# Performance work log

Measured on AMD Instinct MI355X. Metric: run time of the kernel, lower is better.

Reference implementation:

```python
import jax, jax.numpy as jnp
from jax import lax
import numpy as np

D_MODEL = 1024
BATCH = 8
SEQ = 2048
DEPTH = 1

MEM_LEN = 256
HEAD_DIM = 64
NSA_HEADS = 16
NSA_KV_GROUPS = 4
NSA_HPG = NSA_HEADS // NSA_KV_GROUPS
CMP_LEN = 32
CMP_STRIDE = 16
CMP_HIDDEN = 256
SEL_BLOCK = 64
SEL_TOPK = 8
WINDOW = 512
Q_BLOCK = 128
ROPE_THETA = 500000.0
ROPE_DIM = HEAD_DIM // 4
RNN_WIDTH = D_MODEL
RNN_BLOCKS = 16
RNN_BLOCK_DIM = RNN_WIDTH // RNN_BLOCKS
CONV_WIDTH = 4
RGLRU_C = 8.0
XATTN_HEADS = 4
XATTN_WIDTH = XATTN_HEADS * HEAD_DIM
D_FF = 4 * D_MODEL
N_BRANCHES = 3
RMS_EPS = 1e-6

NSA_Q = NSA_HEADS * HEAD_DIM
NSA_KV = NSA_KV_GROUPS * HEAD_DIM
NSA_GATES = NSA_HEADS * 3
IN_WIDTHS = (NSA_Q, NSA_KV, NSA_KV, NSA_KV, NSA_KV, NSA_KV, NSA_KV, NSA_GATES,
             RNN_WIDTH, RNN_WIDTH, XATTN_WIDTH, N_BRANCHES * D_MODEL)
D_IN = sum(IN_WIDTHS)


def rms_norm(x, g):
    xf = x.astype(jnp.float32)
    y = xf * lax.rsqrt(jnp.mean(xf * xf, axis=-1, keepdims=True) + RMS_EPS)
    return (y * g.astype(jnp.float32)).astype(x.dtype)


def masked_softmax(s, mask):
    s = jnp.where(mask, s.astype(jnp.float32), -jnp.inf)
    m = jnp.max(s, axis=-1, keepdims=True)
    m = jnp.where(jnp.isfinite(m), m, 0.0)
    e = jnp.exp(s - m)
    return e / jnp.maximum(jnp.sum(e, axis=-1, keepdims=True), 1e-30)


def rope_tables(pos):
    inv = 1.0 / (ROPE_THETA ** (jnp.arange(0, ROPE_DIM, 2, dtype=jnp.float32) / ROPE_DIM))
    ang = pos.astype(jnp.float32)[:, None] * inv[None, :]
    return jnp.cos(ang), jnp.sin(ang)


def apply_partial_rope(x, cos, sin):
    half = ROPE_DIM // 2
    xf = x.astype(jnp.float32)
    x1 = xf[..., :half]
    x2 = xf[..., half:ROPE_DIM]
    out = jnp.concatenate([x1 * cos - x2 * sin, x2 * cos + x1 * sin, xf[..., ROPE_DIM:]], axis=-1)
    return out.astype(x.dtype)


def cmp_to_sel_weights(n_cmp, n_sel):
    c0 = np.arange(n_cmp)[:, None] * CMP_STRIDE
    s0 = np.arange(n_sel)[None, :] * SEL_BLOCK
    ov = np.clip(np.minimum(c0 + CMP_LEN, s0 + SEL_BLOCK) - np.maximum(c0, s0), 0, None)
    return (ov / CMP_LEN).astype(np.float32)


def compress_blocks(kv, pos_emb, w1, w2):
    B, G, S, hd = kv.shape
    n_cmp = (S - CMP_LEN) // CMP_STRIDE + 1
    idx = jnp.arange(n_cmp)[:, None] * CMP_STRIDE + jnp.arange(CMP_LEN)[None, :]
    blocks = kv[:, :, idx, :] + pos_emb
    flat = blocks.reshape(B, G, n_cmp, CMP_LEN * hd)
    return jax.nn.gelu(flat @ w1) @ w2


def nsa_mixer(q, k_c, v_c, k_s, v_s, k_w, v_w, gates):
    B, G, Hg, S, hd = q.shape
    n_cmp = k_c.shape[2]
    n_sel = S // SEL_BLOCK
    n_top = min(SEL_TOPK, n_sel)
    nq = S // Q_BLOCK
    scale = HEAD_DIM ** -0.5
    c2s = jnp.asarray(cmp_to_sel_weights(n_cmp, n_sel))
    cmp_end = jnp.arange(n_cmp) * CMP_STRIDE + (CMP_LEN - 1)
    ks_blocks = k_s.reshape(B, G, n_sel, SEL_BLOCK, hd)
    vs_blocks = v_s.reshape(B, G, n_sel, SEL_BLOCK, hd)
    kw_pad = jnp.pad(k_w, ((0, 0), (0, 0), (WINDOW, 0), (0, 0)))
    vw_pad = jnp.pad(v_w, ((0, 0), (0, 0), (WINDOW, 0), (0, 0)))
    bi = jnp.arange(B)[:, None, None, None]
    gi = jnp.arange(G)[None, :, None, None]
    blk_ids = jnp.arange(n_sel)

    def block(args):
        i, q_b, g_b = args
        t = i * Q_BLOCK + jnp.arange(Q_BLOCK)
        s_c = jnp.einsum('bghqd,bgnd->bghqn', q_b, k_c) * scale
        p_c = masked_softmax(s_c, cmp_end[None, :] <= t[:, None])
        o_c = jnp.einsum('bghqn,bgnd->bghqd', p_c.astype(q_b.dtype), v_c)
        imp = jnp.einsum('bghqn,ns->bgqs', p_c, c2s)
        cur = (t // SEL_BLOCK)[:, None]
        forced = (blk_ids == 0) | (blk_ids == cur) | (blk_ids == cur - 1)
        future = blk_ids * SEL_BLOCK > t[:, None]
        imp = jnp.where(forced, jnp.inf, jnp.where(future, -jnp.inf, imp))
        _, idx = lax.top_k(imp, n_top)
        k_g = ks_blocks[bi, gi, idx]
        v_g = vs_blocks[bi, gi, idx]
        key_pos = (idx[..., None] * SEL_BLOCK + jnp.arange(SEL_BLOCK)).reshape(B, G, 1, Q_BLOCK, n_top * SEL_BLOCK)
        s_s = jnp.einsum('bghqd,bgqkld->bghqkl', q_b, k_g).reshape(B, G, Hg, Q_BLOCK, n_top * SEL_BLOCK) * scale
        p_s = masked_softmax(s_s, key_pos <= t[:, None])
        o_s = jnp.einsum('bghqkl,bgqkld->bghqd',
                         p_s.astype(q_b.dtype).reshape(B, G, Hg, Q_BLOCK, n_top, SEL_BLOCK), v_g)
        start = i * Q_BLOCK
        k_b = lax.dynamic_slice_in_dim(kw_pad, start, Q_BLOCK + WINDOW, axis=2)
        v_b = lax.dynamic_slice_in_dim(vw_pad, start, Q_BLOCK + WINDOW, axis=2)
        w_pos = start - WINDOW + jnp.arange(Q_BLOCK + WINDOW)
        mask_w = (w_pos[None, :] <= t[:, None]) & (w_pos[None, :] > t[:, None] - WINDOW)
        s_w = jnp.einsum('bghqd,bgkd->bghqk', q_b, k_b) * scale
        p_w = masked_softmax(s_w, mask_w)
        o_w = jnp.einsum('bghqk,bgkd->bghqd', p_w.astype(q_b.dtype), v_b)
        return g_b[..., 0:1] * o_c + g_b[..., 1:2] * o_s + g_b[..., 2:3] * o_w

    q_blocks = jnp.moveaxis(q.reshape(B, G, Hg, nq, Q_BLOCK, hd), 3, 0)
    g_blocks = jnp.moveaxis(gates.reshape(B, G, Hg, nq, Q_BLOCK, 3), 3, 0)
    out = lax.map(block, (jnp.arange(nq), q_blocks, g_blocks))
    out = jnp.moveaxis(out, 0, 3).reshape(B, G, Hg, S, hd)
    return out.transpose(0, 3, 1, 2, 4).reshape(B, S, G * Hg * hd)


def causal_depthwise_conv(x, w, b):
    S = x.shape[1]
    xp = jnp.pad(x, ((0, 0), (CONV_WIDTH - 1, 0), (0, 0)))
    y = b
    for k in range(CONV_WIDTH):
        y = y + xp[:, k:k + S, :] * w[k]
    return y


def rg_lru(xr, w_a, b_a, w_i, b_i, lam):
    B, S, C = xr.shape
    xb = xr.reshape(B, S, RNN_BLOCKS, RNN_BLOCK_DIM)
    r = jax.nn.sigmoid(jnp.einsum('bsnk,nkj->bsnj', xb, w_a).reshape(B, S, C) + b_a)
    gi = jax.nn.sigmoid(jnp.einsum('bsnk,nkj->bsnj', xb, w_i).reshape(B, S, C) + b_i)
    log_a = -RGLRU_C * r.astype(jnp.float32) * jax.nn.softplus(-lam.astype(jnp.float32))
    a = jnp.exp(log_a)
    mult = jnp.sqrt(-jnp.expm1(2.0 * log_a))
    u = mult * (gi * xr).astype(jnp.float32)

    def combine(c1, c2):
        a1, b1 = c1
        a2, b2 = c2
        return a1 * a2, a2 * b1 + b2

    _, h = lax.associative_scan(combine, (a, u), axis=1)
    return h.astype(xr.dtype)


def cross_attention(q_x, mem, g_mem, w_mem_kv, w_xo):
    B, S, _ = q_x.shape
    M = mem.shape[1]
    q = q_x.reshape(B, S, XATTN_HEADS, HEAD_DIM)
    kv = (rms_norm(mem, g_mem) @ w_mem_kv).reshape(B, M, 2, XATTN_HEADS, HEAD_DIM)
    s = jnp.einsum('bshd,bmhd->bhsm', q, kv[:, :, 0]) * (HEAD_DIM ** -0.5)
    p = jax.nn.softmax(s.astype(jnp.float32), axis=-1).astype(q.dtype)
    o = jnp.einsum('bhsm,bmhd->bshd', p, kv[:, :, 1]).reshape(B, S, XATTN_WIDTH)
    return o @ w_xo


def setup_inputs(seed: int = 0) -> dict:
    key = jax.random.key(seed)
    ks = jax.random.split(key, 32)
    L = DEPTH

    def nrm(k, shape, fan_in):
        return jax.random.normal(k, shape, jnp.float32) * (fan_in ** -0.5)

    def gain(k, shape):
        return 1.0 + 0.02 * jax.random.normal(k, shape, jnp.float32)

    def small(k, shape):
        return 0.02 * jax.random.normal(k, shape, jnp.float32)

    u = jax.random.uniform(ks[20], (L, RNN_WIDTH), jnp.float32, 0.9, 0.999) ** (1.0 / RGLRU_C)
    rg_lambda = jnp.log(u) - jnp.log1p(-u)
    return {
        "x": jax.random.normal(ks[0], (BATCH, SEQ, D_MODEL), jnp.float32),
        "mem": jax.random.normal(ks[1], (BATCH, MEM_LEN, D_MODEL), jnp.float32),
        "g_mix": gain(ks[2], (L, D_MODEL)),
        "w_in": nrm(ks[3], (L, D_MODEL, D_IN), D_MODEL),
        "cmp_pos_k": small(ks[4], (L, CMP_LEN, HEAD_DIM)),
        "cmp_pos_v": small(ks[5], (L, CMP_LEN, HEAD_DIM)),
        "w_cmp_k1": nrm(ks[6], (L, CMP_LEN * HEAD_DIM, CMP_HIDDEN), CMP_LEN * HEAD_DIM),
        "w_cmp_k2": nrm(ks[7], (L, CMP_HIDDEN, HEAD_DIM), CMP_HIDDEN),
        "w_cmp_v1": nrm(ks[8], (L, CMP_LEN * HEAD_DIM, CMP_HIDDEN), CMP_LEN * HEAD_DIM),
        "w_cmp_v2": nrm(ks[9], (L, CMP_HIDDEN, HEAD_DIM), CMP_HIDDEN),
        "conv_w": nrm(ks[10], (L, CONV_WIDTH, RNN_WIDTH), CONV_WIDTH),
        "conv_b": small(ks[11], (L, RNN_WIDTH)),
        "w_rg_a": nrm(ks[12], (L, RNN_BLOCKS, RNN_BLOCK_DIM, RNN_BLOCK_DIM), RNN_BLOCK_DIM),
        "b_rg_a": small(ks[13], (L, RNN_WIDTH)),
        "w_rg_i": nrm(ks[14], (L, RNN_BLOCKS, RNN_BLOCK_DIM, RNN_BLOCK_DIM), RNN_BLOCK_DIM),
        "b_rg_i": small(ks[15], (L, RNN_WIDTH)),
        "rg_lambda": rg_lambda,
        "g_mem": gain(ks[16], (L, D_MODEL)),
        "w_mem_kv": nrm(ks[17], (L, D_MODEL, 2 * XATTN_WIDTH), D_MODEL),
        "w_xo": nrm(ks[18], (L, XATTN_WIDTH, D_MODEL), XATTN_WIDTH),
        "w_o": nrm(ks[19], (L, D_MODEL, D_MODEL), D_MODEL),
        "g_mlp": gain(ks[21], (L, D_MODEL)),
        "w_up": nrm(ks[22], (L, D_MODEL, D_FF), D_MODEL),
        "w_down": nrm(ks[23], (L, D_FF, D_MODEL), D_FF),
        "g_final": gain(ks[24], (D_MODEL,)),
    }


def reference(x, mem, g_mix, w_in, cmp_pos_k, cmp_pos_v, w_cmp_k1, w_cmp_k2, w_cmp_v1, w_cmp_v2,
              conv_w, conv_b, w_rg_a, b_rg_a, w_rg_i, b_rg_i, rg_lambda, g_mem, w_mem_kv, w_xo,
              w_o, g_mlp, w_up, w_down, g_final):
    B, S, D = x.shape
    G, Hg, hd = NSA_KV_GROUPS, NSA_HPG, HEAD_DIM
    offsets = np.cumsum(IN_WIDTHS)[:-1].tolist()
    cos, sin = rope_tables(jnp.arange(S))
    n_cmp = (S - CMP_LEN) // CMP_STRIDE + 1
    cos_c, sin_c = rope_tables(jnp.arange(n_cmp) * CMP_STRIDE + (CMP_LEN - 1))

    def to_groups(t):
        return t.reshape(B, S, G, hd).transpose(0, 2, 1, 3)

    h = x
    for l in range(DEPTH):
        u = rms_norm(h, g_mix[l])
        z = u @ w_in[l]
        (q_n, kc_raw, vc_raw, k_s, v_s, k_w, v_w, nsa_g,
         x_rnn, g_rnn, q_x, merge_g) = jnp.split(z, offsets, axis=-1)

        q = q_n.reshape(B, S, G, Hg, hd).transpose(0, 2, 3, 1, 4)
        q = apply_partial_rope(q, cos, sin)
        k_s = apply_partial_rope(to_groups(k_s), cos, sin)
        k_w = apply_partial_rope(to_groups(k_w), cos, sin)
        k_c = compress_blocks(to_groups(kc_raw), cmp_pos_k[l], w_cmp_k1[l], w_cmp_k2[l])
        k_c = apply_partial_rope(k_c, cos_c, sin_c)
        v_c = compress_blocks(to_groups(vc_raw), cmp_pos_v[l], w_cmp_v1[l], w_cmp_v2[l])
# ... rest of the reference not shown
```

## Files before the change

kernel.hip:

```cpp
#include <hip/hip_runtime.h>
#include <hip/hip_cooperative_groups.h>
#include <cstdint>
#include <cstdio>
namespace cg = cooperative_groups;

#ifndef MULTI
#define MULTI 0
#endif

typedef unsigned short bf16_t;
typedef short bf16x8 __attribute__((ext_vector_type(8)));
typedef float f32x4 __attribute__((ext_vector_type(4)));
typedef __bf16 bfv2 __attribute__((ext_vector_type(2)));
typedef float f32x2 __attribute__((ext_vector_type(2)));
typedef unsigned u32x4 __attribute__((ext_vector_type(4)));
typedef unsigned u32x2 __attribute__((ext_vector_type(2)));
#define DEV __device__ __forceinline__
DEV int opaque_tid() { int t = threadIdx.x & 255; asm volatile("" : "+v"(t)); return t; }
DEV int opaque_tid512() { int t = threadIdx.x; asm volatile("" : "+v"(t)); return t; }
#define MFMA16(a, b, c) __builtin_amdgcn_mfma_f32_16x16x32_bf16((a), (b), (c), 0, 0, 0)

constexpr int T = 16384, S = 2048;
constexpr int ZW = 4480;
constexpr int C_Q = 0, C_KC = 1024, C_VC = 1280, C_KS = 1536, C_KW = 1792, C_XR = 2048, C_GR = 3072, C_QX = 4096, C_G = 4352;
// ... 591 lines not shown
            if ((tid & 3) == ct) {
#pragma unroll
                for (int e = 0; e < 16; ++e) sXf[lt * 17 + e] = xv[e];
            }
            u32x4 o0 = {pk2(xv[0], xv[1]), pk2(xv[2], xv[3]), pk2(xv[4], xv[5]), pk2(xv[6], xv[7])};
            u32x4 o1 = {pk2(xv[8], xv[9]), pk2(xv[10], xv[11]), pk2(xv[12], xv[13]), pk2(xv[14], xv[15])};
            *(u32x4*)(sX + lt * 72 + cg) = o0;
            *(u32x4*)(sX + lt * 72 + cg + 8) = o1;
        }
        __syncthreads();
        f32x4 R = (f32x4){0.f, 0.f, 0.f, 0.f}, I = (f32x4){0.f, 0.f, 0.f, 0.f};
#pragma unroll
        for (int ks = 0; ks < 2; ++ks) {
            const bf16x8 af = *(const bf16x8*)(sX + (16 * w + fr) * 72 + 32 * ks + 8 * fq);
            R = MFMA16(af, wa[ks], R); I = MFMA16(af, wi[ks], I);
        }
        if (chunk + 1 < 32) {
            *(u32x4*)(rawn + (lt + 3) * 72 + cg) = xm0; *(u32x4*)(rawn + (lt + 3) * 72 + cg + 8) = xm1;
            if (tid < 12) { *(u32x4*)(rawn + lt * 72 + cg) = xh0; *(u32x4*)(rawn + lt * 72 + cg + 8) = xh1; }
        }
        float hl[4], pc[4];
        float h = 0.f, pcum = 1.f;
#pragma unroll
        for (int j = 0; j < 4; ++j) {
            const float xcv = sXf[(16 * w + 4 * fq + j) * 17 + fr];
            const float rg = sigm(R[j] + ba), gi = sigm(I[j] + bi);
            const float la = rg * cl;
            const float a_ = __expf(la);
            const float mult = sqrtf(fmaxf(1.f - a_ * a_, 0.f));
            const float u = mult * gi * xcv;
            h = a_ * h + u; pcum *= a_;
            hl[j] = h; pc[j] = pcum;
        }
        float A = pcum, H = h;
        float A1 = __shfl_up(A, 16), H1 = __shfl_up(H, 16);
        if (fq >= 1) { H = A * H1 + H; A = A * A1; }
        float A2 = __shfl_up(A, 32), H2 = __shfl_up(H, 32);
        if (fq >= 2) { H = A * H2 + H; A = A * A2; }
        float Ax = __shfl_up(A, 16), Hx = __shfl_up(H, 16);
        const float Ae = fq == 0 ? 1.f : Ax, He = fq == 0 ? 0.f : Hx;
        if (fq == 3) { sSum[w * 16 + fr] = A; sSum[64 + w * 16 + fr] = H; }
        __syncthreads();
        if (chunk + 2 < 32) {
            const u32x4* xp = (const u32x4*)(xbase + (size_t)(tc + 128 + lt) * ZW); xm0 = xp[0]; xm1 = xp[1];
            if (tid < 12) { const u32x4* hp = (const u32x4*)(xbase + (size_t)(tc + 125 + lt) * ZW); xh0 = hp[0]; xh1 = hp[1]; }
        }
        float cin = carry, mycin = 0.f;
#pragma unroll
        for (int ww = 0; ww < 4; ++ww) {
            if (ww == w) mycin = cin;
            cin = sSum[ww * 16 + fr] * cin + sSum[64 + ww * 16 + fr];
        }
        carry = cin;
        const float sq = Ae * mycin + He;
#pragma unroll
        for (int j = 0; j < 4; ++j) {
            const float hfin = hl[j] + pc[j] * sq;
            const size_t grow = (size_t)(b * S + tc + 16 * w + 4 * fq + j);
            bf16_t* op = dry ? ((bf16_t*)(P.ws + W_YX) + grow * 1024 + n * 64 + 16 * ct + fr) : (ZA + grow * ZW + C_GR + n * 64 + 16 * ct + fr);
            *op = f2bf(gelu_t(bf2f(gv[j])) * hfin);
        }
    }
}

constexpr float EXPC = 0.125f * 1.4426950408889634f;
struct AttnAcc { f32x4 o[4][2]; float m[2], l[2]; };
DEV void attn_init(AttnAcc& a) {
#pragma unroll
    for (int d = 0; d < 4; ++d)
#pragma unroll
        for (int q = 0; q < 2; ++q) a.o[d][q] = (f32x4){0.f, 0.f, 0.f, 0.f};
    a.m[0] = a.m[1] = -INFINITY; a.l[0] = a.l[1] = 0.f;
}
DEV bf16x8 mk8(unsigned a, unsigned b, unsigned c, unsigned d) { u32x4 u = {a, b, c, d}; return __builtin_bit_cast(bf16x8, u); }

template <class MF>
DEV void attn_step(const bf16_t* sK, const bf16_t* sVt, int vstride, const bf16x8 (&qf)[2][2], AttnAcc& st, const MF& mf, int fr, int fq) {
    f32x4 s[4][2];
#pragma unroll
    for (int kt = 0; kt < 4; ++kt) {
        s[kt][0] = (f32x4){0.f, 0.f, 0.f, 0.f}; s[kt][1] = (f32x4){0.f, 0.f, 0.f, 0.f};
#pragma unroll
        for (int ks = 0; ks < 2; ++ks) {
            const bf16x8 kf = *(const bf16x8*)(sK + (16 * kt + fr) * 72 + 32 * ks + 8 * fq);
            s[kt][0] = MFMA16(kf, qf[0][ks], s[kt][0]);
            s[kt][1] = MFMA16(kf, qf[1][ks], s[kt][1]);
        }
    }
#pragma unroll
    for (int qt = 0; qt < 2; ++qt) {
        float mx = -INFINITY;
#pragma unroll
        for (int kt = 0; kt < 4; ++kt)
#pragma unroll
            for (int j = 0; j < 4; ++j) {
                const float v = mf(qt, 16 * kt + 4 * fq + j) ? s[kt][qt][j] : -INFINITY;
                s[kt][qt][j] = v; mx = fmaxf(mx, v);
            }
        mx = fmaxf(mx, __shfl_xor(mx, 16)); mx = fmaxf(mx, __shfl_xor(mx, 32));
        const float mn = fmaxf(st.m[qt], mx);
        float alpha = 1.f, msub = 0.f;
        if (mn != -INFINITY) { alpha = __builtin_amdgcn_exp2f((st.m[qt] - mn) * EXPC); msub = mn; }
        st.m[qt] = mn;
        float ps = 0.f;
#pragma unroll
        for (int kt = 0; kt < 4; ++kt)
#pragma unroll
            for (int j = 0; j < 4; ++j) { const float p = __builtin_amdgcn_exp2f((s[kt][qt][j] - msub) * EXPC); s[kt][qt][j] = p; ps += p; }
        st.l[qt] = st.l[qt] * alpha + ps;
#pragma unroll
        for (int dt = 0; dt < 4; ++dt) st.o[dt][qt] *= alpha;
    }
#pragma unroll
    for (int ks = 0; ks < 2; ++ks) {
        bf16x8 pf[2];
#pragma unroll
        for (int qt = 0; qt < 2; ++qt)
            pf[qt] = mk8(pk2(s[2 * ks][qt][0], s[2 * ks][qt][1]), pk2(s[2 * ks][qt][2], s[2 * ks][qt][3]),
                         pk2(s[2 * ks + 1][qt][0], s[2 * ks + 1][qt][1]), pk2(s[2 * ks + 1][qt][2], s[2 * ks + 1][qt][3]));
#pragma unroll
        for (int dt = 0; dt < 4; ++dt) {
            const u32x2 v0 = *(const u32x2*)(sVt + (16 * dt + fr) * vstride + 32 * ks + 4 * fq);
            const u32x2 v1 = *(const u32x2*)(sVt + (16 * dt + fr) * vstride + 32 * ks + 16 + 4 * fq);
            const bf16x8 vf = mk8(v0.x, v0.y, v1.x, v1.y);
            st.o[dt][0] = MFMA16(vf, pf[0], st.o[dt][0]);
            st.o[dt][1] = MFMA16(vf, pf[1], st.o[dt][1]);
        }
    }
}
DEV void attn_step_fast(const bf16_t* sK, const bf16_t* sVt, const bf16x8 (&qf)[2][2], AttnAcc& st, const float (&bitoff)[2], int fr, int fq) {
    f32x4 s[4][2];
#pragma unroll
    for (int kt = 0; kt < 4; ++kt) {
        s[kt][0] = (f32x4){0.f, 0.f, 0.f, 0.f}; s[kt][1] = (f32x4){0.f, 0.f, 0.f, 0.f};
#pragma unroll
        for (int ks = 0; ks < 2; ++ks) {
            const bf16x8 kf = *(const bf16x8*)(sK + (16 * kt + fr) * 72 + 32 * ks + 8 * fq);
            s[kt][0] = MFMA16(kf, qf[0][ks], s[kt][0]);
            s[kt][1] = MFMA16(kf, qf[1][ks], s[kt][1]);
        }
    }
#pragma unroll
    for (int qt = 0; qt < 2; ++qt) {
        float mx = fmaxf(fmaxf(s[0][qt][0], s[0][qt][1]), fmaxf(s[0][qt][2], s[0][qt][3]));
#pragma unroll
        for (int kt = 1; kt < 4; ++kt) mx = fmaxf(mx, fmaxf(fmaxf(s[kt][qt][0], s[kt][qt][1]), fmaxf(s[kt][qt][2], s[kt][qt][3])));
        mx = fmaxf(mx, __shfl_xor(mx, 16)); mx = fmaxf(mx, __shfl_xor(mx, 32));
        const float mn = fmaxf(st.m[qt], mx);
        const float alpha = __builtin_amdgcn_exp2f((st.m[qt] - mn) * EXPC);
        st.m[qt] = mn;
        const float off = bitoff[qt] - mn * EXPC;
        float ps = 0.f;
#pragma unroll
        for (int kt = 0; kt < 4; ++kt)
#pragma unroll
            for (int j = 0; j < 4; ++j) { const float p = __builtin_amdgcn_exp2f(fmaf(s[kt][qt][j], EXPC, off)); s[kt][qt][j] = p; ps += p; }
        st.l[qt] = st.l[qt] * alpha + ps;
#pragma unroll
        for (int dt = 0; dt < 4; ++dt) st.o[dt][qt] *= alpha;
    }
#pragma unroll
    for (int ks = 0; ks < 2; ++ks) {
        bf16x8 pf[2];
#pragma unroll
        for (int qt = 0; qt < 2; ++qt)
            pf[qt] = mk8(pk2(s[2 * ks][qt][0], s[2 * ks][qt][1]), pk2(s[2 * ks][qt][2], s[2 * ks][qt][3]),
                         pk2(s[2 * ks + 1][qt][0], s[2 * ks + 1][qt][1]), pk2(s[2 * ks + 1][qt][2], s[2 * ks + 1][qt][3]));
#pragma unroll
        for (int dt = 0; dt < 4; ++dt) {
            const u32x2 v0 = *(const u32x2*)(sVt + (16 * dt + fr) * 72 + 32 * ks + 4 * fq);
            const u32x2 v1 = *(const u32x2*)(sVt + (16 * dt + fr) * 72 + 32 * ks + 16 + 4 * fq);
            const bf16x8 vf = mk8(v0.x, v0.y, v1.x, v1.y);
            st.o[dt][0] = MFMA16(vf, pf[0], st.o[dt][0]);
            st.o[dt][1] = MFMA16(vf, pf[1], st.o[dt][1]);
        }
    }
}
DEV void attn_fold_out(bf16_t* const (&op)[2], const AttnAcc& st, const float (&gate)[2]) {
#pragma unroll
    for (int qt = 0; qt < 2; ++qt) {
        float l = st.l[qt];
        l += __shfl_xor(l, 16); l += __shfl_xor(l, 32);
        const float sc = gate[qt] * __builtin_amdgcn_rcpf(fmaxf(l, 1e-30f));
#pragma unroll
        for (int dt = 0; dt < 4; ++dt) {
            const uint2 pv = *(const uint2*)(op[qt] + 16 * dt);
            f32x4 r = st.o[dt][qt] * sc;
            r[0] += lo_f(pv.x); r[1] += hi_f(pv.x); r[2] += lo_f(pv.y); r[3] += hi_f(pv.y);
            *(uint2*)(op[qt] + 16 * dt) = make_uint2(pk2(r[0], r[1]), pk2(r[2], r[3]));
        }
    }
}
DEV void attn_fold(f32x4 (&tot)[4][2], const AttnAcc& st, const float (&gate)[2]) {
#pragma unroll
    for (int qt = 0; qt < 2; ++qt) {
        float l = st.l[qt];
        l += __shfl_xor(l, 16); l += __shfl_xor(l, 32);
        const float sc = gate[qt] * __builtin_amdgcn_rcpf(fmaxf(l, 1e-30f));
#pragma unroll
        for (int dt = 0; dt < 4; ++dt) tot[dt][qt] += st.o[dt][qt] * sc;
    }
}
DEV void ld64(u32x4 (&r)[2], const bf16_t* src, size_t sstride, int tid) {
#pragma unroll
    for (int i = 0; i < 2; ++i) { const int c = tid + 256 * i; r[i] = *(const u32x4*)(src + (size_t)(c >> 3) * sstride + (c & 7) * 8); }
}
DEV void st64(bf16_t* dst, const u32x4 (&r)[2], int tid) {
#pragma unroll
    for (int i = 0; i < 2; ++i) { const int c = tid + 256 * i; *(u32x4*)(dst + (c >> 3) * 72 + (c & 7) * 8) = r[i]; }
}

#define OUTP(QT) ((dry ? (bf16_t*)(P.ws + W_YX) + (size_t)(b * S + tq[QT]) * 1024 : ZA + (size_t)(b * S + tq[QT]) * ZW + C_Q) + head * 64 + 4 * fq)
#define LOAD_GATE(G2, BR) float G2[2]; { G2[0] = bf2f(ZA[(size_t)(b * S + tq[0]) * ZW + C_G + head * 3 + (BR)]); G2[1] = bf2f(ZA[(size_t)(b * S + tq[1]) * ZW + C_G + head * 3 + (BR)]); }
struct MaskAll { DEV bool operator()(int, int) const { return true; } };
struct MaskSel { unsigned bit[2]; int t[2]; int k0; DEV bool operator()(int qt, int kk) const { return bit[qt] && (k0 + kk <= t[qt]); } };
struct MaskWin { int t[2]; int k0; DEV bool operator()(int qt, int kk) const { const int k = k0 + kk; return k <= t[qt] && k > t[qt] - 512; } };

DEV void xattn_job(const Params& P, int job, char* smem, bool dry) {
    char* aux = (char*)P.out;
    bf16_t* ZA = (bf16_t*)(P.ws + W_ZA);
    const int qb = job & 15, h = (job >> 4) & 3, b = job >> 6;
    bf16_t* sK = (bf16_t*)smem;
    bf16_t* sVt = sK + 64 * 72;
    const int tid = opaque_tid(), w = tid >> 6, lane = tid & 63, fr = lane & 15, fq = lane >> 4;
    const int t0 = qb * 128 + w * 32;
    bf16x8 qf[2][2];
#pragma unroll
    for (int qt = 0; qt < 2; ++qt)
#pragma unroll
        for (int ks = 0; ks < 2; ++ks) qf[qt][ks] = *(const bf16x8*)(ZA + (size_t)(b * S + t0 + 16 * qt + fr) * ZW + C_QX + h * 64 + 32 * ks + 8 * fq);
    const bf16_t* MK = (const bf16_t*)(aux + O_MEMK) + (size_t)(b * 4 + h) * 256 * 64;
    const bf16_t* MVT = (const bf16_t*)(aux + O_MEMVT) + (size_t)(b * 4 + h) * 64 * 256;
    AttnAcc st; attn_init(st);
    u32x4 rk[2], rv[2];
    ld64(rk, MK, 64, tid); ld64(rv, MVT, 256, tid);
#pragma unroll 1
    for (int jb = 0; jb < 4; ++jb) {
        __syncthreads();
        st64(sK, rk, tid); st64(sVt, rv, tid);
        __syncthreads();
        if (jb + 1 < 4) { ld64(rk, MK + (size_t)(jb + 1) * 64 * 64, 64, tid); ld64(rv, MVT + (jb + 1) * 64, 256, tid); }
        __builtin_amdgcn_sched_barrier(0);
        { const float z2[2] = {0.f, 0.f}; attn_step_fast(sK, sVt, qf, st, z2, fr, fq); }
    }
    f32x4 tot[4][2];
#pragma unroll
    for (int dt = 0; dt < 4; ++dt) { tot[dt][0] = (f32x4){0.f, 0.f, 0.f, 0.f}; tot[dt][1] = (f32x4){0.f, 0.f, 0.f, 0.f}; }
    const float one[2] = {1.f, 1.f};
    attn_fold(tot, st, one);
#pragma unroll
    for (int qt = 0; qt < 2; ++qt)
#pragma unroll
        for (int dt = 0; dt < 4; ++dt)
            *(uint2*)((dry ? (bf16_t*)(P.ws + W_Y) + (size_t)(b * S + t0 + 16 * qt + fr) * 1024 : ZA + (size_t)(b * S + t0 + 16 * qt + fr) * ZW + C_QX) + h * 64 + 16 * dt + 4 * fq) =
                make_uint2(pk2(tot[dt][qt][0], tot[dt][qt][1]), pk2(tot[dt][qt][2], tot[dt][qt][3]));
}

DEV void nsa_job(const Params& P, int job, char* smem, bool dry) {
    char* aux = (char*)P.out;
    bf16_t* ZA = (bf16_t*)(P.ws + W_ZA);
    const int bg = job & 31, qb = 63 - (job >> 5), b = bg >> 2, g = bg & 3, t0 = qb * 32;
    bf16_t* sK = (bf16_t*)smem;
    bf16_t* sVt = (bf16_t*)(smem + 18432);
    float* sImp = (float*)(smem + 18432 + 17408);
    unsigned* sSel = (unsigned*)(smem + 18432 + 17408 + 16384);
    const int tid = opaque_tid(), w = tid >> 6, lane = tid & 63, fr = lane & 15, fq = lane >> 4;
    const int head = g * 4 + w;
    int tq[2];
    bf16x8 qf[2][2];
#pragma unroll
    for (int qt = 0; qt < 2; ++qt) {
        tq[qt] = t0 + 16 * qt + fr;
        const bf16_t* rowp = ZA + (size_t)(b * S + tq[qt]) * ZW;
#pragma unroll
        for (int ks = 0; ks < 2; ++ks) qf[qt][ks] = *(const bf16x8*)(rowp + C_Q + head * 64 + 32 * ks + 8 * fq);
    }
    f32x4 tot[4][2];
#pragma unroll
    for (int dt = 0; dt < 4; ++dt) { tot[dt][0] = (f32x4){0.f, 0.f, 0.f, 0.f}; tot[dt][1] = (f32x4){0.f, 0.f, 0.f, 0.f}; }

    {
        const bf16_t* KC = (const bf16_t*)(aux + O_KC) + (size_t)bg * 128 * 64;
        const bf16_t* VCT = (const bf16_t*)(aux + O_VCT) + (size_t)bg * 64 * 128;
        __syncthreads();
#pragma unroll
        for (int i = 0; i < 4; ++i) {
            const int c = tid + 256 * i;
            { const int r = c >> 3, k = (c & 7) * 8; *(u32x4*)(sK + r * 72 + k) = *(const u32x4*)(KC + r * 64 + k); }
            { const int r = c >> 4, k = (c & 15) * 8; *(u32x4*)(sVt + r * 136 + k) = *(const u32x4*)(VCT + r * 128 + k); }
        }
        __syncthreads();
#pragma unroll
        for (int qt = 0; qt < 2; ++qt) {
            const float g0 = bf2f(ZA[(size_t)(b * S + tq[qt]) * ZW + C_G + head * 3 + 0]);
            f32x4 s[8];
#pragma unroll
            for (int kt = 0; kt < 8; ++kt) {
                s[kt] = (f32x4){0.f, 0.f, 0.f, 0.f};
#pragma unroll
                for (int ks = 0; ks < 2; ++ks) {
                    const bf16x8 kf = *(const bf16x8*)(sK + (16 * kt + fr) * 72 + 32 * ks + 8 * fq);
                    s[kt] = MFMA16(kf, qf[qt][ks], s[kt]);
                }
            }
            float mx = -INFINITY;
#pragma unroll
            for (int kt = 0; kt < 8; ++kt)
#pragma unroll
                for (int j = 0; j < 4; ++j) {
                    const int n = 16 * kt + 4 * fq + j;
                    const float v = (n < NCMP && 16 * n + 31 <= tq[qt]) ? s[kt][j] : -INFINITY;
                    s[kt][j] = v; mx = fmaxf(mx, v);
                }
            mx = fmaxf(mx, __shfl_xor(mx, 16)); mx = fmaxf(mx, __shfl_xor(mx, 32));
            const float msub = (mx == -INFINITY) ? 0.f : mx;
            float ps = 0.f;
#pragma unroll
            for (int kt = 0; kt < 8; ++kt)
#pragma unroll
                for (int j = 0; j < 4; ++j) { const float p = __builtin_amdgcn_exp2f((s[kt][j] - msub) * EXPC); s[kt][j] = p; ps += p; }
            ps += __shfl_xor(ps, 16); ps += __shfl_xor(ps, 32);
            const float inv = __builtin_amdgcn_rcpf(fmaxf(ps, 1e-30f));
            float bprev = 0.f;
#pragma unroll
            for (int kt = 0; kt < 8; ++kt) {
                s[kt] *= inv;
                const float a = s[kt][0] + s[kt][1] + s[kt][2] + 0.5f * s[kt][3];
                const float bq = 0.5f * s[kt][3];
                const float x = __shfl(bq, (lane + 48) & 63);
                const float y = __shfl(bprev, (lane + 48) & 63);
                sImp[(w * 32 + 16 * qt + fr) * 32 + 4 * kt + fq] = a + (fq > 0 ? x : y);
                bprev = bq;
            }
#pragma unroll
            for (int ks = 0; ks < 4; ++ks) {
                const f32x4 pa = s[2 * ks] * g0, pb = s[2 * ks + 1] * g0;
                const bf16x8 pf = mk8(pk2(pa[0], pa[1]), pk2(pa[2], pa[3]), pk2(pb[0], pb[1]), pk2(pb[2], pb[3]));
#pragma unroll
                for (int dt = 0; dt < 4; ++dt) {
                    const u32x2 v0 = *(const u32x2*)(sVt + (16 * dt + fr) * 136 + 32 * ks + 4 * fq);
                    const u32x2 v1 = *(const u32x2*)(sVt + (16 * dt + fr) * 136 + 32 * ks + 16 + 4 * fq);
                    tot[dt][qt] = MFMA16(mk8(v0.x, v0.y, v1.x, v1.y), pf, tot[dt][qt]);
                }
            }
            __builtin_amdgcn_sched_barrier(0);
        }
    }
#pragma unroll
    for (int qt = 0; qt < 2; ++qt) {
        bf16_t* op = (dry ? (bf16_t*)(P.ws + W_YX) + (size_t)(b * S + tq[qt]) * 1024 : ZA + (size_t)(b * S + tq[qt]) * ZW + C_Q) + head * 64 + 4 * fq;
#pragma unroll
        for (int dt = 0; dt < 4; ++dt) *(uint2*)(op + 16 * dt) = pk4(tot[dt][qt]);
    }
    __syncthreads();
    {
        float myv[4];
#pragma unroll
        for (int i = 0; i < 4; ++i) {
            const int pidx = tid + 256 * i, q = pidx >> 5, m = pidx & 31;
            const int t = t0 + q, cur = t >> 6;
            const float sum = ((sImp[(0 * 32 + q) * 32 + m] + sImp[(1 * 32 + q) * 32 + m]) + sImp[(2 * 32 + q) * 32 + m]) + sImp[(3 * 32 + q) * 32 + m];
            const bool forced = (m == 0) || (m == cur) || (m == cur - 1);
            const bool future = m * 64 > t;
            myv[i] = forced ? INFINITY : (future ? -INFINITY : sum);
        }
        if (tid == 0) sSel[32] = 0u;
        __syncthreads();
#pragma unroll
        for (int i = 0; i < 4; ++i) { const int pidx = tid + 256 * i; sImp[pidx] = myv[i]; }
        __syncthreads();
        unsigned wun = 0u;
#pragma unroll
        for (int i = 0; i < 4; ++i) {
            const int pidx = tid + 256 * i, q = pidx >> 5, m = pidx & 31;
            const float v = myv[i];
            int rank = 0;
#pragma unroll
            for (int m2 = 0; m2 < 32; ++m2) {
                const float o = sImp[q * 32 + m2];
                rank += (o > v || (o == v && m2 < m)) ? 1 : 0;
            }
            const bool selb = (rank < 8) && (v > -INFINITY);
            const unsigned long long bal = __ballot(selb);
            const unsigned mk = (unsigned)(bal >> (32 * (lane >> 5)));
            if ((lane & 31) == 0) sSel[q] = mk;
            wun |= (unsigned)bal | (unsigned)(bal >> 32);
        }
        if (lane == 0) atomicOr(&sSel[32], wun);
    }
    __syncthreads();
    __shared__ unsigned s_xuni[2];
    if (tid == 0) s_xuni[threadIdx.x >> 8] = sSel[32];
    __syncthreads();
    const unsigned uni = s_xuni[0] | s_xuni[1];
    const int jmax = (t0 + 31) >> 6;
    {
        AttnAcc st; attn_init(st);
        const bf16_t* Kb = ZA + (size_t)(b * S) * ZW + C_KS + g * 64;
        const bf16_t* Vb = (const bf16_t*)(P.ws + W_VST) + (size_t)bg * 64 * S;
        unsigned rem = uni & ((2u << jmax) - 1u);
        u32x4 rk[2], rv[2];
        if (rem) { const int j0 = __builtin_ctz(rem); ld64(rk, Kb + (size_t)(j0 * 64) * ZW, ZW, tid); ld64(rv, Vb + j0 * 64, S, tid); }
#pragma unroll 1
        while (rem) {
            const int jb = __builtin_ctz(rem);
            rem &= rem - 1u;
            __syncthreads();
            st64(sK, rk, tid); st64(sVt, rv, tid);
            __syncthreads();
            if (rem) { const int jn = __builtin_ctz(rem); ld64(rk, Kb + (size_t)(jn * 64) * ZW, ZW, tid); ld64(rv, Vb + jn * 64, S, tid); }
            __builtin_amdgcn_sched_barrier(0);
            if (jb * 64 + 63 <= t0) {
                const float bo[2] = {((sSel[fr] >> jb) & 1u) ? 0.f : -INFINITY, ((sSel[16 + fr] >> jb) & 1u) ? 0.f : -INFINITY};
                attn_step_fast(sK, sVt, qf, st, bo, fr, fq);
            } else {
                MaskSel mf; mf.bit[0] = (sSel[fr] >> jb) & 1u; mf.bit[1] = (sSel[16 + fr] >> jb) & 1u; mf.t[0] = tq[0]; mf.t[1] = tq[1]; mf.k0 = jb * 64;
                attn_step(sK, sVt, 72, qf, st, mf, fr, fq);
            }
        }
        { LOAD_GATE(g1, 1) bf16_t* const op2[2] = {OUTP(0), OUTP(1)}; attn_fold_out(op2, st, g1); }
    }
    {
        AttnAcc st; attn_init(st);
        const bf16_t* Kb = ZA + (size_t)(b * S) * ZW + C_KW + g * 64;
        const bf16_t* Vb = (const bf16_t*)(P.ws + W_VWT) + (size_t)bg * 64 * S;
#pragma unroll
        for (int qt = 0; qt < 2; ++qt) {
            const int npad = 511 - tq[qt];
            if (npad > 0) { st.m[qt] = 0.f; st.l[qt] = (fq == 0) ? (float)npad : 0.f; }
        }
        int jlo = t0 - 511; jlo = jlo < 0 ? 0 : (jlo >> 6);
        u32x4 rk[2], rv[2];
        ld64(rk, Kb + (size_t)(jlo * 64) * ZW, ZW, tid); ld64(rv, Vb + jlo * 64, S, tid);
#pragma unroll 1
        for (int jb = jlo; jb <= jmax; ++jb) {
            __syncthreads();
            st64(sK, rk, tid); st64(sVt, rv, tid);
            __syncthreads();
            if (jb < jmax) { ld64(rk, Kb + (size_t)((jb + 1) * 64) * ZW, ZW, tid); ld64(rv, Vb + (jb + 1) * 64, S, tid); }
            __builtin_amdgcn_sched_barrier(0);
            if (jb * 64 + 63 <= t0 && jb * 64 > t0 + 31 - 512) {
                const float z2[2] = {0.f, 0.f};
                attn_step_fast(sK, sVt, qf, st, z2, fr, fq);
            } else {
                MaskWin mf; mf.t[0] = tq[0]; mf.t[1] = tq[1]; mf.k0 = jb * 64;
                attn_step(sK, sVt, 72, qf, st, mf, fr, fq);
            }
        }
        { LOAD_GATE(g2, 2) bf16_t* const op2[2] = {OUTP(0), OUTP(1)}; attn_fold_out(op2, st, g2); }
    }
}


#define XB_TMO      128
#define XB_XCNT(j)  (256  + 64 * (j))
#define XB_XSUB(j)  (1280 + 64 * (j))
#define XB_XGEN(j)  (2304 + 64 * (j))
#define XB_TOP      3328
#define XB_TOPGEN   3392
#define XCD_BAR_WORDS 3456
#define XB_SPIN_CAP (1u << 18)
#define LAS __attribute__((address_space(3)))
DEV unsigned xb_ld(unsigned* p) { return __hip_atomic_load(p, __ATOMIC_RELAXED, __HIP_MEMORY_SCOPE_AGENT); }
DEV unsigned xb_add(unsigned* p, unsigned v) { return __hip_atomic_fetch_add(p, v, __ATOMIC_RELAXED, __HIP_MEMORY_SCOPE_AGENT); }
DEV unsigned xb_xcc_id() { return (unsigned)__builtin_amdgcn_s_getreg((3 << 11) | 20) & 0xFu; }
#define XB_SPIN(cond, bar) do { unsigned _sp = 0; while (cond) { __builtin_amdgcn_s_sleep(1); \
    if ((++_sp & 255u) == 0u) { if (xb_ld(&(bar)[XB_TMO])) break; if (_sp > XB_SPIN_CAP) { atomicAdd(&(bar)[XB_TMO], 1u); break; } } } } while (0)
struct XcdBarrier { unsigned* bar; unsigned x; volatile LAS unsigned* st; };
DEV XcdBarrier xcd_barrier_post(unsigned* bar, volatile LAS unsigned* st) {
    XcdBarrier b; b.bar = bar; b.x = xb_xcc_id(); b.st = st;
    if (threadIdx.x == 0) (void)xb_add(&bar[XB_XCNT(b.x)], 1u);
    return b;
}
DEV void xcd_barrier_complete(unsigned* bar, unsigned x, unsigned& nloc, unsigned& nx) {
    const unsigned G = gridDim.x * gridDim.y * gridDim.z;
    unsigned sum, cnt, mine, sp = 0u;
    for (;;) {
        sum = 0u; cnt = 0u; mine = 0u;
#pragma unroll
        for (unsigned j = 0; j < 16; ++j) { const unsigned c = xb_ld(&bar[XB_XCNT(j)]); sum += c; cnt += (c > 0u) ? 1u : 0u; mine = (j == x) ? c : mine; }
        if (sum == G) break;
        __builtin_amdgcn_s_sleep(1);
        if ((++sp & 255u) == 0u) { if (xb_ld(&bar[XB_TMO])) break; if (sp > XB_SPIN_CAP) { atomicAdd(&bar[XB_TMO], 1u); break; } }
    }
    nloc = mine > 0u ? mine : 1u; nx = cnt > 0u ? cnt : 1u;
}
DEV void xcd_barrier(const XcdBarrier& b) {
    asm volatile("s_waitcnt vmcnt(0)" ::: "memory");
    __syncthreads();
    if (threadIdx.x == 0) {
        unsigned* bar = b.bar;
        __builtin_amdgcn_s_waitcnt(0);
        unsigned nloc = b.st[0], nx = b.st[1];
        if (nloc == 0u) { xcd_barrier_complete(bar, b.x, nloc, nx); b.st[0] = nloc; b.st[1] = nx; }
        const unsigned old = xb_add(&bar[XB_XSUB(b.x)], 1u);
        const unsigned gen = old / nloc;
        if (old + 1u == (gen + 1u) * nloc) {
            __builtin_amdgcn_fence(__ATOMIC_RELEASE, "agent");
            asm volatile("s_waitcnt vmcnt(0)" ::: "memory");
            const unsigned og = xb_add(&bar[XB_TOP], 1u);
            const unsigned tg = og / nx;
            if (og + 1u == (tg + 1u) * nx) xb_add(&bar[XB_TOPGEN], 1u);
            else XB_SPIN(xb_ld(&bar[XB_TOPGEN]) == tg, bar);
            __builtin_amdgcn_fence(__ATOMIC_ACQUIRE, "agent");
            xb_add(&bar[XB_XGEN(b.x)], 1u);
            asm volatile("s_waitcnt vmcnt(0)" ::: "memory");
        } else {
            XB_SPIN(xb_ld(&bar[XB_XGEN(b.x)]) == gen, bar);
            __builtin_amdgcn_fence(__ATOMIC_ACQUIRE, "agent");
            asm volatile("s_waitcnt vmcnt(0)" ::: "memory");
        }
    }
    __syncthreads();
}
constexpr size_t W_BAR = 252 * MiB;

constexpr int HALF_SMEM = 56320;
constexpr int SMEM_BYTES = 131072;

extern __shared__ __attribute__((aligned(16))) char dyn_smem[];
#define RUN_PG8(EPI_T, EPI_OBJ, A_, LDA_, BT_, LDB_, M_, N_, K_) { pg8::Gemm g_; g_.A = (A_); g_.Bt = (BT_); g_.M = (M_); g_.N = (N_); g_.K = (K_); g_.lda = (LDA_); g_.ldb = (LDB_); \
        pg8::StaticOrder so_; so_.init((M_), (N_), (int)gridDim.x, (int)blockIdx.x); __syncthreads(); \
        pg8::gemm_phase<EPI_T, pg8::StaticOrder, true, true>((PG8_LAS unsigned char*)dyn_smem, g_, so_, (EPI_OBJ)); __syncthreads(); }

template <int PH, bool DRY = false>
DEV void run_phase(const Params& P, char* smem) {
    const int nb = gridDim.x, bid = blockIdx.x, sub = opaque_tid512() >> 8;
    char* hsm = smem + sub * HALF_SMEM;
    char* aux = (char*)P.out;
// ... 119 lines not shown
```

Before: 1.256 ms.

## Remap NSA waves to query rows, double-buffer KV tiles, skip unselected halves

Reassigns the NSA attention mapping so each wave covers 8 query rows across all 4 heads of a KV group, rather than one head over 32 rows. Each selected 64-key block is then shared by queries whose selection bits are correlated, and a wave-wide ballot skips the half-tile (or whole tile) when no lane selected the block. Importance scores are reduced across heads with shuffles before the store, removing the 4-way sum in shared memory. K tiles now use an 80-element LDS stride and K/V tiles are double-buffered, dropping one barrier per iteration. The cost is extra LDS use and a more complex control flow.

```diff
diff --git a/kernel.hip b/kernel.hip
--- a/kernel.hip
+++ b/kernel.hip
@@ -697,7 +697,7 @@
         s[kt][0] = (f32x4){0.f, 0.f, 0.f, 0.f}; s[kt][1] = (f32x4){0.f, 0.f, 0.f, 0.f};
 #pragma unroll
         for (int ks = 0; ks < 2; ++ks) {
-            const bf16x8 kf = *(const bf16x8*)(sK + (16 * kt + fr) * 72 + 32 * ks + 8 * fq);
+            const bf16x8 kf = *(const bf16x8*)(sK + (16 * kt + fr) * 80 + 32 * ks + 8 * fq);
             s[kt][0] = MFMA16(kf, qf[0][ks], s[kt][0]);
             s[kt][1] = MFMA16(kf, qf[1][ks], s[kt][1]);
         }
@@ -750,7 +750,7 @@
         s[kt][0] = (f32x4){0.f, 0.f, 0.f, 0.f}; s[kt][1] = (f32x4){0.f, 0.f, 0.f, 0.f};
 #pragma unroll
         for (int ks = 0; ks < 2; ++ks) {
-            const bf16x8 kf = *(const bf16x8*)(sK + (16 * kt + fr) * 72 + 32 * ks + 8 * fq);
+            const bf16x8 kf = *(const bf16x8*)(sK + (16 * kt + fr) * 80 + 32 * ks + 8 * fq);
             s[kt][0] = MFMA16(kf, qf[0][ks], s[kt][0]);
             s[kt][1] = MFMA16(kf, qf[1][ks], s[kt][1]);
         }
@@ -791,6 +791,45 @@
         }
     }
 }
+template <int QT>
+DEV void attn_half_fast(const bf16_t* sK, const bf16_t* sVt, const bf16x8 (&qf)[2][2], AttnAcc& st, float bitoff, int fr, int fq) {
+    f32x4 s[4];
+#pragma unroll
+    for (int kt = 0; kt < 4; ++kt) {
+        s[kt] = (f32x4){0.f, 0.f, 0.f, 0.f};
+#pragma unroll
+        for (int ks = 0; ks < 2; ++ks) {
+            const bf16x8 kf = *(const bf16x8*)(sK + (16 * kt + fr) * 80 + 32 * ks + 8 * fq);
+            s[kt] = MFMA16(kf, qf[QT][ks], s[kt]);
+        }
+    }
+    float mx = fmaxf(fmaxf(s[0][0], s[0][1]), fmaxf(s[0][2], s[0][3]));
+#pragma unroll
+    for (int kt = 1; kt < 4; ++kt) mx = fmaxf(mx, fmaxf(fmaxf(s[kt][0], s[kt][1]), fmaxf(s[kt][2], s[kt][3])));
+    mx = fmaxf(mx, __shfl_xor(mx, 16)); mx = fmaxf(mx, __shfl_xor(mx, 32));
+    const float mn = fmaxf(st.m[QT], mx);
+    const float alpha = __builtin_amdgcn_exp2f((st.m[QT] - mn) * EXPC);
+    st.m[QT] = mn;
+    const float off = bitoff - mn * EXPC;
+    float ps = 0.f;
+#pragma unroll
+    for (int kt = 0; kt < 4; ++kt)
+#pragma unroll
+        for (int j = 0; j < 4; ++j) { const float p = __builtin_amdgcn_exp2f(fmaf(s[kt][j], EXPC, off)); s[kt][j] = p; ps += p; }
+    st.l[QT] = st.l[QT] * alpha + ps;
+#pragma unroll
+    for (int dt = 0; dt < 4; ++dt) st.o[dt][QT] *= alpha;
+#pragma unroll
+    for (int ks = 0; ks < 2; ++ks) {
+        const bf16x8 pf = mk8(pk2(s[2 * ks][0], s[2 * ks][1]), pk2(s[2 * ks][2], s[2 * ks][3]), pk2(s[2 * ks + 1][0], s[2 * ks + 1][1]), pk2(s[2 * ks + 1][2], s[2 * ks + 1][3]));
+#pragma unroll
+        for (int dt = 0; dt < 4; ++dt) {
+            const u32x2 v0 = *(const u32x2*)(sVt + (16 * dt + fr) * 72 + 32 * ks + 4 * fq);
+            const u32x2 v1 = *(const u32x2*)(sVt + (16 * dt + fr) * 72 + 32 * ks + 16 + 4 * fq);
+            st.o[dt][QT] = MFMA16(mk8(v0.x, v0.y, v1.x, v1.y), pf, st.o[dt][QT]);
+        }
+    }
+}
 DEV void attn_fold_out(bf16_t* const (&op)[2], const AttnAcc& st, const float (&gate)[2]) {
 #pragma unroll
     for (int qt = 0; qt < 2; ++qt) {
@@ -820,9 +859,9 @@
 #pragma unroll
     for (int i = 0; i < 2; ++i) { const int c = tid + 256 * i; r[i] = *(const u32x4*)(src + (size_t)(c >> 3) * sstride + (c & 7) * 8); }
 }
-DEV void st64(bf16_t* dst, const u32x4 (&r)[2], int tid) {
-#pragma unroll
-    for (int i = 0; i < 2; ++i) { const int c = tid + 256 * i; *(u32x4*)(dst + (c >> 3) * 72 + (c & 7) * 8) = r[i]; }
+DEV void st64(bf16_t* dst, const u32x4 (&r)[2], int tid, int stride) {
+#pragma unroll
+    for (int i = 0; i < 2; ++i) { const int c = tid + 256 * i; *(u32x4*)(dst + (c >> 3) * stride + (c & 7) * 8) = r[i]; }
 }
 
 #define OUTP(QT) ((dry ? (bf16_t*)(P.ws + W_YX) + (size_t)(b * S + tq[QT]) * 1024 : ZA + (size_t)(b * S + tq[QT]) * ZW + C_Q) + head * 64 + 4 * fq)
@@ -836,7 +875,7 @@
     bf16_t* ZA = (bf16_t*)(P.ws + W_ZA);
     const int qb = job & 15, h = (job >> 4) & 3, b = job >> 6;
     bf16_t* sK = (bf16_t*)smem;
-    bf16_t* sVt = sK + 64 * 72;
+    bf16_t* sVt = sK + 64 * 80;
     const int tid = opaque_tid(), w = tid >> 6, lane = tid & 63, fr = lane & 15, fq = lane >> 4;
     const int t0 = qb * 128 + w * 32;
     bf16x8 qf[2][2];
@@ -852,7 +891,7 @@
 #pragma unroll 1
     for (int jb = 0; jb < 4; ++jb) {
         __syncthreads();
-        st64(sK, rk, tid); st64(sVt, rv, tid);
+        st64(sK, rk, tid, 80); st64(sVt, rv, tid, 72);
         __syncthreads();
         if (jb + 1 < 4) { ld64(rk, MK + (size_t)(jb + 1) * 64 * 64, 64, tid); ld64(rv, MVT + (jb + 1) * 64, 256, tid); }
         __builtin_amdgcn_sched_barrier(0);
@@ -876,16 +915,18 @@
     bf16_t* ZA = (bf16_t*)(P.ws + W_ZA);
     const int bg = job & 31, qb = 63 - (job >> 5), b = bg >> 2, g = bg & 3, t0 = qb * 32;
     bf16_t* sK = (bf16_t*)smem;
-    bf16_t* sVt = (bf16_t*)(smem + 18432);
-    float* sImp = (float*)(smem + 18432 + 17408);
-    unsigned* sSel = (unsigned*)(smem + 18432 + 17408 + 16384);
+    bf16_t* sVt = (bf16_t*)(smem + 20480);
+    float* sImp = (float*)(smem + 38912);
+    unsigned* sSel = (unsigned*)(smem + 38912 + 4096);
+    constexpr int KVBUF = 9728;
     const int tid = opaque_tid(), w = tid >> 6, lane = tid & 63, fr = lane & 15, fq = lane >> 4;
-    const int head = g * 4 + w;
+    const int head = g * 4 + (fr & 3);
+    const int qi0 = 8 * w + (fr >> 2);
     int tq[2];
     bf16x8 qf[2][2];
 #pragma unroll
     for (int qt = 0; qt < 2; ++qt) {
-        tq[qt] = t0 + 16 * qt + fr;
+        tq[qt] = t0 + qi0 + 4 * qt;
         const bf16_t* rowp = ZA + (size_t)(b * S + tq[qt]) * ZW;
 #pragma unroll
         for (int ks = 0; ks < 2; ++ks) qf[qt][ks] = *(const bf16x8*)(rowp + C_Q + head * 64 + 32 * ks + 8 * fq);
@@ -901,7 +942,7 @@
 #pragma unroll
         for (int i = 0; i < 4; ++i) {
             const int c = tid + 256 * i;
-            { const int r = c >> 3, k = (c & 7) * 8; *(u32x4*)(sK + r * 72 + k) = *(const u32x4*)(KC + r * 64 + k); }
+            { const int r = c >> 3, k = (c & 7) * 8; *(u32x4*)(sK + r * 80 + k) = *(const u32x4*)(KC + r * 64 + k); }
             { const int r = c >> 4, k = (c & 15) * 8; *(u32x4*)(sVt + r * 136 + k) = *(const u32x4*)(VCT + r * 128 + k); }
         }
         __syncthreads();
@@ -914,7 +955,7 @@
                 s[kt] = (f32x4){0.f, 0.f, 0.f, 0.f};
 #pragma unroll
                 for (int ks = 0; ks < 2; ++ks) {
-                    const bf16x8 kf = *(const bf16x8*)(sK + (16 * kt + fr) * 72 + 32 * ks + 8 * fq);
+                    const bf16x8 kf = *(const bf16x8*)(sK + (16 * kt + fr) * 80 + 32 * ks + 8 * fq);
                     s[kt] = MFMA16(kf, qf[qt][ks], s[kt]);
                 }
             }
@@ -944,7 +985,9 @@
                 const float bq = 0.5f * s[kt][3];
                 const float x = __shfl(bq, (lane + 48) & 63);
                 const float y = __shfl(bprev, (lane + 48) & 63);
-                sImp[(w * 32 + 16 * qt + fr) * 32 + 4 * kt + fq] = a + (fq > 0 ? x : y);
+                float iv = a + (fq > 0 ? x : y);
+                iv += __shfl_xor(iv, 1); iv += __shfl_xor(iv, 2);
+                if ((fr & 3) == 0) sImp[(qi0 + 4 * qt) * 32 + 4 * kt + fq] = iv;
                 bprev = bq;
             }
 #pragma unroll
@@ -974,7 +1017,7 @@
         for (int i = 0; i < 4; ++i) {
             const int pidx = tid + 256 * i, q = pidx >> 5, m = pidx & 31;
             const int t = t0 + q, cur = t >> 6;
-            const float sum = ((sImp[(0 * 32 + q) * 32 + m] + sImp[(1 * 32 + q) * 32 + m]) + sImp[(2 * 32 + q) * 32 + m]) + sImp[(3 * 32 + q) * 32 + m];
+            const float sum = sImp[q * 32 + m];
             const bool forced = (m == 0) || (m == cur) || (m == cur - 1);
             const bool future = m * 64 > t;
             myv[i] = forced ? INFINITY : (future ? -INFINITY : sum);
@@ -1016,21 +1059,27 @@
         unsigned rem = uni & ((2u << jmax) - 1u);
         u32x4 rk[2], rv[2];
         if (rem) { const int j0 = __builtin_ctz(rem); ld64(rk, Kb + (size_t)(j0 * 64) * ZW, ZW, tid); ld64(rv, Vb + j0 * 64, S, tid); }
+        __syncthreads();
+        int it = 0;
 #pragma unroll 1
         while (rem) {
             const int jb = __builtin_ctz(rem);
             rem &= rem - 1u;
-            __syncthreads();
-            st64(sK, rk, tid); st64(sVt, rv, tid);
+            bf16_t* sKb = (bf16_t*)smem + (it & 1) * KVBUF; bf16_t* sVb = sKb + 64 * 80; ++it;
+            st64(sKb, rk, tid, 80); st64(sVb, rv, tid, 72);
             __syncthreads();
             if (rem) { const int jn = __builtin_ctz(rem); ld64(rk, Kb + (size_t)(jn * 64) * ZW, ZW, tid); ld64(rv, Vb + jn * 64, S, tid); }
             __builtin_amdgcn_sched_barrier(0);
+            const unsigned b0 = (sSel[qi0] >> jb) & 1u, b1 = (sSel[qi0 + 4] >> jb) & 1u;
             if (jb * 64 + 63 <= t0) {
-                const float bo[2] = {((sSel[fr] >> jb) & 1u) ? 0.f : -INFINITY, ((sSel[16 + fr] >> jb) & 1u) ? 0.f : -INFINITY};
-                attn_step_fast(sK, sVt, qf, st, bo, fr, fq);
+                const bool need0 = __builtin_amdgcn_ballot_w64(b0 != 0u) != 0ull, need1 = __builtin_amdgcn_ballot_w64(b1 != 0u) != 0ull;
+                const float bo[2] = {b0 ? 0.f : -INFINITY, b1 ? 0.f : -INFINITY};
+                if (need0 && need1) attn_step_fast(sKb, sVb, qf, st, bo, fr, fq);
+                else if (need0) attn_half_fast<0>(sKb, sVb, qf, st, bo[0], fr, fq);
+                else if (need1) attn_half_fast<1>(sKb, sVb, qf, st, bo[1], fr, fq);
             } else {
-                MaskSel mf; mf.bit[0] = (sSel[fr] >> jb) & 1u; mf.bit[1] = (sSel[16 + fr] >> jb) & 1u; mf.t[0] = tq[0]; mf.t[1] = tq[1]; mf.k0 = jb * 64;
-                attn_step(sK, sVt, 72, qf, st, mf, fr, fq);
+                MaskSel mf; mf.bit[0] = b0; mf.bit[1] = b1; mf.t[0] = tq[0]; mf.t[1] = tq[1]; mf.k0 = jb * 64;
+                attn_step(sKb, sVb, 72, qf, st, mf, fr, fq);
             }
         }
         { LOAD_GATE(g1, 1) bf16_t* const op2[2] = {OUTP(0), OUTP(1)}; attn_fold_out(op2, st, g1); }
@@ -1047,19 +1096,20 @@
         int jlo = t0 - 511; jlo = jlo < 0 ? 0 : (jlo >> 6);
         u32x4 rk[2], rv[2];
         ld64(rk, Kb + (size_t)(jlo * 64) * ZW, ZW, tid); ld64(rv, Vb + jlo * 64, S, tid);
+        __syncthreads();
 #pragma unroll 1
         for (int jb = jlo; jb <= jmax; ++jb) {
-            __syncthreads();
-            st64(sK, rk, tid); st64(sVt, rv, tid);
+            bf16_t* sKb = (bf16_t*)smem + ((jb - jlo) & 1) * KVBUF; bf16_t* sVb = sKb + 64 * 80;
+            st64(sKb, rk, tid, 80); st64(sVb, rv, tid, 72);
             __syncthreads();
             if (jb < jmax) { ld64(rk, Kb + (size_t)((jb + 1) * 64) * ZW, ZW, tid); ld64(rv, Vb + (jb + 1) * 64, S, tid); }
             __builtin_amdgcn_sched_barrier(0);
             if (jb * 64 + 63 <= t0 && jb * 64 > t0 + 31 - 512) {
                 const float z2[2] = {0.f, 0.f};
-                attn_step_fast(sK, sVt, qf, st, z2, fr, fq);
+                attn_step_fast(sKb, sVb, qf, st, z2, fr, fq);
             } else {
                 MaskWin mf; mf.t[0] = tq[0]; mf.t[1] = tq[1]; mf.k0 = jb * 64;
-                attn_step(sK, sVt, 72, qf, st, mf, fr, fq);
+                attn_step(sKb, sVb, 72, qf, st, mf, fr, fq);
             }
         }
         { LOAD_GATE(g2, 2) bf16_t* const op2[2] = {OUTP(0), OUTP(1)}; attn_fold_out(op2, st, g2); }
```

Measured after the change: 1.233 ms. Within noise of the previous version (-1.8%).
